# Kernel tuning notes

Hardware: AMD Instinct MI355X
Metric: run time of the kernel (lower is better)

## Reference

```python
"""Hybrid parallel-branch decoder trunk (Griffin-style gated merge of three causal token mixers).

Each of DEPTH layers computes
    h   = RMSNorm(x)
    P   = h @ W_in                     (one combined projection, columns partitioned among all branches)
    yA  = chunked causal spatial gating (gMLP):   u * (tril(W_s) v + b)   per 128-position chunk, 8 groups
    yB  = short gated conv (LFM2 style):          B * conv3_causal(C * x_in), depthwise
    yC  = DSA sparse attention: lightning indexer -> top-k keys per query -> gathered softmax attention
          with a T5 relative-position bias (table shared by all layers)
    each branch y_i *= silu(z_i)       (Mamba-style widening gate)
    m   = sum_i sigmoid(g_i) * (y_i @ P_i)   (per-channel sigmoid gate per branch, D_MODEL wide)
    x   = x + m @ W_o
followed by a final RMSNorm.

Inputs: x (BATCH, SEQ, D_MODEL) float32 and per-layer stacked weights (leading DEPTH axis).
Output: (BATCH, SEQ, D_MODEL).
"""
import math
import jax, jax.numpy as jnp
from jax import lax

D_MODEL = 2048
BATCH = 4
SEQ = 4096
DEPTH = 4

EPS = 1e-6
CHUNK = 128
A_GROUPS = 8
A_WIDTH = 1024
A_GROUP_DIM = A_WIDTH // A_GROUPS
B_WIDTH = 1024
SHORT_CONV = 3
ATTN_HEADS = 8
ATTN_HEAD_DIM = 128
C_WIDTH = ATTN_HEADS * ATTN_HEAD_DIM
IDX_HEADS = 16
IDX_HEAD_DIM = 64
TOPK_MAX = 256
Q_BLOCK = 128
NUM_BUCKETS = 32
MAX_DISTANCE = 128
NEG_INF = -1e30

SECTION_SIZES = (
    A_WIDTH, A_WIDTH, A_WIDTH,
    B_WIDTH, B_WIDTH, B_WIDTH, B_WIDTH,
    C_WIDTH, C_WIDTH, C_WIDTH, C_WIDTH,
    IDX_HEADS * IDX_HEAD_DIM, IDX_HEAD_DIM, IDX_HEADS,
    D_MODEL, D_MODEL, D_MODEL,
)
IN_COLS = 18512


def rmsnorm(x, g):
    xf = x.astype(jnp.float32)
    y = xf * lax.rsqrt(jnp.mean(xf * xf, axis=-1, keepdims=True) + EPS)
    return (y * g.astype(jnp.float32)).astype(x.dtype)


def t5_bucket(dist):
    """Causal T5 bucket of distance t - s >= 0 (int32) -> bucket in [0, NUM_BUCKETS)."""
    n = jnp.maximum(dist, 0)
    max_exact = NUM_BUCKETS // 2
    nf = jnp.maximum(n, 1).astype(jnp.float32)
    large = max_exact + (jnp.log(nf / max_exact) / math.log(MAX_DISTANCE / max_exact)
                         * (NUM_BUCKETS - max_exact)).astype(jnp.int32)
    large = jnp.minimum(large, NUM_BUCKETS - 1)
    return jnp.where(n < max_exact, n, large)


def split_columns(p):
    outs = []
    off = 0
    for size in SECTION_SIZES:
        outs.append(p[..., off:off + size])
        off += size
    return outs


def spatial_gating(u, v, ws, bias):
    """gMLP spatial gating on 128-position chunks, causal within chunk.
    u, v: (B, L, A_WIDTH); ws: (A_GROUPS, CHUNK, CHUNK); bias: (A_GROUPS, CHUNK)."""
    b_, L, _ = v.shape
    n_chunks = L // CHUNK
    mask = jnp.tril(jnp.ones((CHUNK, CHUNK), dtype=bool))
    ws = jnp.where(mask[None], ws, jnp.zeros_like(ws))
    v5 = v.reshape(b_, n_chunks, CHUNK, A_GROUPS, A_GROUP_DIM)
    mixed = jnp.einsum('gts,bnsgc->bntgc', ws, v5) + bias.T[None, None, :, :, None]
    return u * mixed.reshape(b_, L, A_WIDTH)


def short_gated_conv(gate_b, gate_c, x_in, conv_w):
    """B * causal_depthwise_conv3(C * x_in). conv_w: (SHORT_CONV, B_WIDTH)."""
    cx = gate_c * x_in
    conv = lax.conv_general_dilated(
        cx, conv_w[:, None, :].astype(cx.dtype), window_strides=(1,),
        padding=[(SHORT_CONV - 1, 0)], dimension_numbers=('NWC', 'WIO', 'NWC'),
        feature_group_count=B_WIDTH)
    return gate_b * conv


def dsa_attention(q, k, v, iq, ik, iw, rel_bias, topk):
    """DSA: indexer I[t,s] = sum_h w[t,h] relu(q_idx[t,h].k_idx[s]); keep top-k causal keys per query,
    gather them and run softmax attention with T5 relative bias.
    q,k,v: (B, L, C_WIDTH); iq: (B, L, IDX_HEADS*IDX_HEAD_DIM); ik: (B, L, IDX_HEAD_DIM); iw: (B, L, IDX_HEADS)."""
    b_, L, _ = q.shape
    nb = L // Q_BLOCK
    qb_all = q.reshape(b_, nb, Q_BLOCK, ATTN_HEADS, ATTN_HEAD_DIM).swapaxes(0, 1)
    iq_all = iq.reshape(b_, nb, Q_BLOCK, IDX_HEADS, IDX_HEAD_DIM).swapaxes(0, 1)
    iw_all = (iw * (IDX_HEADS ** -0.5 * IDX_HEAD_DIM ** -0.5)).reshape(
        b_, nb, Q_BLOCK, IDX_HEADS).swapaxes(0, 1)
    k4 = k.reshape(b_, L, ATTN_HEADS, ATTN_HEAD_DIM)
    v4 = v.reshape(b_, L, ATTN_HEADS, ATTN_HEAD_DIM)
    key_pos = jnp.arange(L, dtype=jnp.int32)
    starts = jnp.arange(nb, dtype=jnp.int32) * Q_BLOCK
    scale = ATTN_HEAD_DIM ** -0.5
    gather = jax.vmap(lambda tb, ib: tb[ib])

    def block(args):
        qb, iqb, iwb, start = args
        qpos = start + jnp.arange(Q_BLOCK, dtype=jnp.int32)
        rel = jax.nn.relu(jnp.einsum('bqhd,bsd->bqsh', iqb, ik))
        score = jnp.einsum('bqsh,bqh->bqs', rel, iwb).astype(jnp.float32)
        causal = key_pos[None, None, :] <= qpos[None, :, None]
        score = jnp.where(causal, score, NEG_INF)
        _, idx = lax.top_k(score, topk)
        k_sel = gather(k4, idx)
        v_sel = gather(v4, idx)
        dist = qpos[None, :, None] - idx
        bias = rel_bias[t5_bucket(dist)].astype(jnp.float32)
        logits = jnp.einsum('bqhd,bqkhd->bqhk', qb, k_sel).astype(jnp.float32) * scale
        logits = logits + jnp.transpose(bias, (0, 1, 3, 2))
        logits = jnp.where((dist >= 0)[:, :, None, :], logits, NEG_INF)
        p = jax.nn.softmax(logits, axis=-1)
        return jnp.einsum('bqhk,bqkhd->bqhd', p.astype(v_sel.dtype), v_sel)

    out = lax.map(block, (qb_all, iq_all, iw_all, starts))
    return out.swapaxes(0, 1).reshape(b_, L, C_WIDTH)


def setup_inputs(seed: int = 0) -> dict:
    key = jax.random.key(seed)
    ks = jax.random.split(key, 14)
    f32 = jnp.float32
    nrm = lambda k, shape, s: jax.random.normal(k, shape, f32) * s
    return {
        "x": nrm(ks[0], (BATCH, SEQ, D_MODEL), 1.0),
        "norm_g": 1.0 + nrm(ks[1], (DEPTH, D_MODEL), 0.02),
        "w_in": nrm(ks[2], (DEPTH, D_MODEL, IN_COLS), D_MODEL ** -0.5),
        "a_ws": nrm(ks[3], (DEPTH, A_GROUPS, CHUNK, CHUNK), CHUNK ** -0.5),
        "a_b": 1.0 + nrm(ks[4], (DEPTH, A_GROUPS, CHUNK), 0.1),
        "b_conv": nrm(ks[5], (DEPTH, SHORT_CONV, B_WIDTH), SHORT_CONV ** -0.5),
        "p_a": nrm(ks[6], (DEPTH, A_WIDTH, D_MODEL), A_WIDTH ** -0.5),
        "p_b": nrm(ks[7], (DEPTH, B_WIDTH, D_MODEL), B_WIDTH ** -0.5),
        "p_c": nrm(ks[8], (DEPTH, C_WIDTH, D_MODEL), C_WIDTH ** -0.5),
        "w_o": nrm(ks[9], (DEPTH, D_MODEL, D_MODEL), D_MODEL ** -0.5),
        "rel_bias": nrm(ks[10], (NUM_BUCKETS, ATTN_HEADS), 0.5),
        "final_g": 1.0 + nrm(ks[11], (D_MODEL,), 0.02),
    }


def reference(x, norm_g, w_in, a_ws, a_b, b_conv, p_a, p_b, p_c, w_o, rel_bias, final_g):
    L = x.shape[1]
    topk = min(TOPK_MAX, L // 4)
    for l in range(DEPTH):
        h = rmsnorm(x, norm_g[l])
        proj = jnp.einsum('bsd,de->bse', h, w_in[l])
        (a_u, a_v, a_z, b_bg, b_cg, b_x, b_z, c_q, c_k, c_v, c_z,
         i_q, i_k, i_w, g_a, g_b, g_c) = split_columns(proj)
        y_a = spatial_gating(a_u, a_v, a_ws[l], a_b[l]) * jax.nn.silu(a_z)
        y_b = short_gated_conv(b_bg, b_cg, b_x, b_conv[l]) * jax.nn.silu(b_z)
        y_c = dsa_attention(c_q, c_k, c_v, i_q, i_k, i_w, rel_bias, topk) * jax.nn.silu(c_z)
        m = (jax.nn.sigmoid(g_a) * (y_a @ p_a[l])
             + jax.nn.sigmoid(g_b) * (y_b @ p_b[l])
             + jax.nn.sigmoid(g_c) * (y_c @ p_c[l]))
        x = x + m @ w_o[l]
    return rmsnorm(x, final_g)
```

## Files before the change

kernel.hip:

```cpp
#include <hip/hip_runtime.h>
#include <hip/hip_cooperative_groups.h>
#include <cstdio>
#include <cmath>
namespace cg = cooperative_groups;

#ifndef MULTI_LAUNCH
#define MULTI_LAUNCH 0
#endif

#ifndef PROBE_MIX
#define PROBE_MIX 0
#endif
#ifndef PROBE_DUP
#define PROBE_DUP 0
#endif
#define LAS __attribute__((address_space(3)))
typedef unsigned short bf16_t;
typedef short bf16x8 __attribute__((ext_vector_type(8)));
typedef float f32x4 __attribute__((ext_vector_type(4)));
typedef float f32x16 __attribute__((ext_vector_type(16)));
typedef unsigned u32x4 __attribute__((ext_vector_type(4)));
typedef unsigned u32x2 __attribute__((ext_vector_type(2)));

constexpr int DM = 2048, NB = 4, SL = 4096, DEPTH = 4, MT = NB * SL;
// ... 7 lines not shown
constexpr size_t SZ_WTIN1 = (size_t)NP * DM * 2;
constexpr size_t WS_WTPA = WS_WTIN + SZ_WTIN1 * DEPTH;
constexpr size_t SZ_WTP1 = (size_t)DM * 1024 * 2;
constexpr size_t WS_WTPB = WS_WTPA + SZ_WTP1 * DEPTH;
constexpr size_t WS_WTPC = WS_WTPB + SZ_WTP1 * DEPTH;
constexpr size_t WS_WTO = WS_WTPC + SZ_WTP1 * DEPTH;
constexpr size_t SZ_WTO1 = (size_t)DM * DM * 2;
constexpr size_t WS_AWS = WS_WTO + SZ_WTO1 * DEPTH;
constexpr size_t SZ_AWS1 = (size_t)8 * 128 * 128 * 2;
constexpr size_t WS_H = WS_AWS + SZ_AWS1 * DEPTH;
constexpr size_t WS_P = WS_H + (size_t)MT * DM * 2;
constexpr size_t WS_X = WS_P + (size_t)MT * NP * 2;
constexpr size_t WS_YA = WS_X + (size_t)MT * DM * 4;
constexpr size_t WS_YB = WS_YA + (size_t)MT * 1024 * 2;
constexpr size_t WS_YC = WS_YB + (size_t)MT * 1024 * 2;
constexpr size_t WS_T = WS_YC + (size_t)MT * 1024 * 2;
constexpr size_t WS_MM = WS_T + (size_t)MT * DM * 4;
constexpr size_t WS_S = WS_MM + (size_t)MT * DM * 2;
constexpr size_t WS_MASK = WS_S + (size_t)MT * SL * 4;
constexpr size_t WS_VT = WS_MASK + (size_t)MT * 64 * 8;
constexpr size_t WS_BAR = WS_VT + (size_t)MT * 1024 * 2;
constexpr size_t WS_END = WS_BAR + 16384;

constexpr size_t WS_IKF = WS_S;
constexpr int LDS_BYTES = 131072 + 64;

struct Params {
    const float *x, *norm_g, *w_in, *a_ws, *a_b, *b_conv, *p_a, *p_b, *p_c, *w_o, *rel_bias, *final_g;
    float* out;
    unsigned char* ws;
    int ph_lo, ph_hi;
};

__device__ __forceinline__ unsigned cvt_pk_bf16(float lo, float hi) { unsigned r; asm("v_cvt_pk_bf16_f32 %0, %1, %2" : "=v"(r) : "v"(lo), "v"(hi)); return r; }
__device__ __forceinline__ int otid() { int t = __builtin_amdgcn_workitem_id_x(); asm volatile("" : "+v"(t)); return t; }
__device__ __forceinline__ float bf_lo(unsigned w) { return __uint_as_float(w << 16); }
__device__ __forceinline__ float bf_hi(unsigned w) { return __uint_as_float(w & 0xffff0000u); }
__device__ __forceinline__ float bf2f(bf16_t b) { return __uint_as_float(((unsigned)b) << 16); }
__device__ __forceinline__ float fast_exp2(float x) { return __builtin_amdgcn_exp2f(x); }
__device__ __forceinline__ float sigmoidf_(float x) { return __builtin_amdgcn_rcpf(1.0f + __expf(-x)); }
__device__ __forceinline__ float siluf_(float x) { return x * sigmoidf_(x); }

namespace pg8 {
constexpr int BM = 256, BK = 64, HALF = 128, HTB = HALF * BK * 2, STAGE_BYTES = 8 * HTB, NXCD = 8, WGM = 8;
__host__ __device__ __forceinline__ int lds_byte(int r, int c) { const int st = (r >> 4) * 2 + (c >> 5), rr = r & 15, cc = c & 31, ob = rr * 64 + cc * 2; return st * 1024 + (ob ^ (((ob >> 9) & 1) << 5)); }
__host__ __device__ __forceinline__ void stage_rc(int b, int& R, int& C) { const int st = b / 1024, sb = b % 1024, swz = sb ^ (((sb >> 9) & 1) << 5); R = (st >> 1) * 16 + swz / 64; C = (st & 1) * 32 + (swz % 64) / 2; }
__host__ __device__ __forceinline__ int perm32(int rho) { const int n = rho >> 4, i = rho & 15; return 8 * (i >> 2) + 4 * n + (i & 3); }
struct Unit { int pm, pn; };
struct Gemm { const bf16_t* A; const bf16_t* Bt; int M, N, K; };
struct StaticOrder {
    int nM, nN, nwg, G, c;
    __host__ __device__ void init(int M, int N, int G_, int c_) { nM = M / BM; nN = N / BM; nwg = nM * nN; G = G_; c = c_; }
    __host__ __device__ bool next(int i, Unit& u) const {
        const int L = i * G + c; if (L >= nwg) return false;
        const int wgid = (L & 7) * (nwg >> 3) + (L >> 3);
        int gid, within;
        if (nN == 8) { gid = wgid >> 6; within = wgid & 63; } else { gid = wgid / 584; within = wgid - gid * 584; }
        u.pm = gid * 8 + (within & 7); u.pn = within >> 3; return true;
    }
};

template <class Epi>
__device__ __forceinline__ void gemm_phase(LAS unsigned char* lds, const Gemm g, const StaticOrder& S, const Epi& E) {
    const int tid = otid(), wid = __builtin_amdgcn_readfirstlane(tid >> 6), lane = tid & 63, wr = wid >> 2, wc = wid & 3, fr = lane & 15, fq = lane >> 4;
    const int K = g.K, nt = K / BK;
    unsigned voffA[2], voffB[2];
// ... 52 lines not shown
            PG8_LDA(At, 1, 1); PG8_STAGE(PG8_SB(1, 0), b3, voffB); PG8_STAGE(PG8_SB(1, 1), b3 + hstep, voffB); PG8_STAGE(PG8_SA(1, 0), a3, voffA);
            PG8_WAIT_V(8); PG8_WAIT_L(0); PG8_BAR; PG8_MMA(1, 0, At, B0); PG8_MMA(1, 1, At, B1); PG8_BAR; PG8_SCHED;
        }
        if (wr == 0) PG8_BAR;
        E(acc, cur, wr, wc, fr, fq);
        if (!has_next) break;
#pragma unroll
        for (int a = 0; a < 2; ++a)
#pragma unroll
            for (int b = 0; b < 2; ++b)
#pragma unroll
                for (int m = 0; m < 4; ++m)
#pragma unroll
                    for (int n = 0; n < 2; ++n) acc[a][b][m][n] = (f32x4){0.f, 0.f, 0.f, 0.f};
        cur = nxt; cA = nA; cB = nB; ++ui;
        if (wr == 1) PG8_BAR;
    }
    PG8_WAIT_V(0);
    PG8_BAR;
#undef PG8_SA
#undef PG8_SB
#undef PG8_STAGE
#undef PG8_LDA
#undef PG8_LDB
#undef PG8_MMA
#undef PG8_WAIT_V
#undef PG8_WAIT_L
#undef PG8_BAR
#undef PG8_SCHED
}
}

struct EpiAll {
    int mode; bf16_t* O; int ldc; int sig_from; const bf16_t* G; float* T; bf16_t* Mout; const float* Xin; float* Xout; bf16_t* IKF;
    __device__ __forceinline__ void operator()(const f32x4 (&acc)[2][2][4][2], const pg8::Unit& u, int wr, int wc, int fr, int fq) const {
        const int row0 = u.pm * 256 + wr * 64 + fr, col0 = u.pn * 256 + wc * 32 + 8 * fq;
        if (mode == 0) {
            for (int dup_ = 0; dup_ < 1 + ((PROBE_DUP >> 7) & 1); ++dup_)
#pragma unroll
            for (int bj = 0; bj < 2; ++bj) {
                const bool sg = (u.pn * 2 + bj) >= sig_from;
                const int col = col0 + bj * 128;
#pragma unroll
                for (int ai = 0; ai < 2; ++ai)
#pragma unroll
                    for (int m = 0; m < 4; ++m) { const size_t row = (size_t)(row0 + ai * 128 + m * 16);
                        f32x4 v0 = acc[ai][bj][m][0], v1 = acc[ai][bj][m][1];
                        if (sg) {
#pragma unroll
                            for (int j = 0; j < 4; ++j) { v0[j] = sigmoidf_(v0[j]); v1[j] = sigmoidf_(v1[j]); } }
                        u32x4 w; w.x = cvt_pk_bf16(v0[0], v0[1]); w.y = cvt_pk_bf16(v0[2], v0[3]); w.z = cvt_pk_bf16(v1[0], v1[1]); w.w = cvt_pk_bf16(v1[2], v1[3]);
                        *(u32x4*)(O + row * ldc + col) = w;
                        if (col >= IK && col < IK + 64) {
                            const int kg = (col - IK) >> 3;
                            *(u32x4*)(IKF + ((row >> 5) * 4 + (kg >> 1)) * 512 + (((int)row & 31) + 32 * (kg & 1)) * 8) = w; }
                    }
            }
        } else if (mode <= 3) {
            u32x4 gw[2], tw[2], gn[2], tn[2], gm[2], tm[2];
#define EPI_LD(s_, G_, T_) do { const int bj_ = (s_) >> 2, ai_ = ((s_) >> 1) & 1, mb_ = ((s_) & 1) * 2; \
                _Pragma("unroll") for (int mm = 0; mm < 2; ++mm) { const size_t row = (size_t)(row0 + ai_ * 128 + (mb_ + mm) * 16); const int col = col0 + bj_ * 128; \
                    G_[mm] = *(const u32x4*)(G + row * NP + col); if (mode >= 2) T_[mm] = *(const u32x4*)(Mout + row * DM + col); } } while (0)
            EPI_LD(0, gw, tw); EPI_LD(1, gn, tn);
#pragma unroll
            for (int s = 0; s < 8; ++s) { const int bj = s >> 2, ai = (s >> 1) & 1, mb = (s & 1) * 2, col = col0 + bj * 128;
                if (s < 6) EPI_LD(s + 2, gm, tm);
                asm volatile("" ::: "memory");
#pragma unroll
                for (int mm = 0; mm < 2; ++mm) { const int m = mb + mm; const size_t row = (size_t)(row0 + ai * 128 + m * 16);
                    f32x4 v0 = acc[ai][bj][m][0], v1 = acc[ai][bj][m][1];
                    v0[0] *= bf_lo(gw[mm].x); v0[1] *= bf_hi(gw[mm].x); v0[2] *= bf_lo(gw[mm].y); v0[3] *= bf_hi(gw[mm].y);
                    v1[0] *= bf_lo(gw[mm].z); v1[1] *= bf_hi(gw[mm].z); v1[2] *= bf_lo(gw[mm].w); v1[3] *= bf_hi(gw[mm].w);
                    if (mode >= 2) { v0[0] += bf_lo(tw[mm].x); v0[1] += bf_hi(tw[mm].x); v0[2] += bf_lo(tw[mm].y); v0[3] += bf_hi(tw[mm].y);
                        v1[0] += bf_lo(tw[mm].z); v1[1] += bf_hi(tw[mm].z); v1[2] += bf_lo(tw[mm].w); v1[3] += bf_hi(tw[mm].w); }
                    u32x4 w; w.x = cvt_pk_bf16(v0[0], v0[1]); w.y = cvt_pk_bf16(v0[2], v0[3]); w.z = cvt_pk_bf16(v1[0], v1[1]); w.w = cvt_pk_bf16(v1[2], v1[3]);
                    *(u32x4*)(Mout + row * DM + col) = w; }
                asm volatile("" ::: "memory");
#pragma unroll
                for (int mm = 0; mm < 2; ++mm) { gw[mm] = gn[mm]; tw[mm] = tn[mm]; gn[mm] = gm[mm]; tn[mm] = tm[mm]; }
            }
#undef EPI_LD
        } else {
            f32x4 xa[2], xb[2], xan[2], xbn[2];
#define EPI_LD(s_, A_, B_) do { const int bj_ = (s_) >> 2, ai_ = ((s_) >> 1) & 1, mb_ = ((s_) & 1) * 2; \
                _Pragma("unroll") for (int mm = 0; mm < 2; ++mm) { const size_t o = (size_t)(row0 + ai_ * 128 + (mb_ + mm) * 16) * DM + col0 + bj_ * 128; \
                    A_[mm] = *(const f32x4*)(Xin + o); B_[mm] = *(const f32x4*)(Xin + o + 4); } } while (0)
            EPI_LD(0, xa, xb);
#pragma unroll
            for (int s = 0; s < 8; ++s) { const int bj = s >> 2, ai = (s >> 1) & 1, mb = (s & 1) * 2;
                if (s < 7) EPI_LD(s + 1, xan, xbn);
                asm volatile("" ::: "memory");
#pragma unroll
                for (int mm = 0; mm < 2; ++mm) { const size_t o = (size_t)(row0 + ai * 128 + (mb + mm) * 16) * DM + col0 + bj * 128;
                    *(f32x4*)(Xout + o) = xa[mm] + acc[ai][bj][mb + mm][0]; *(f32x4*)(Xout + o + 4) = xb[mm] + acc[ai][bj][mb + mm][1]; }
                asm volatile("" ::: "memory");
// ... 60 lines not shown
        f32x4 v[2];
        if (first < cnt) tcvt_load(src, ld_src, (first / ntn) * 64, (first % ntn) * 64, mode, v);
        for (int j = first; j < cnt; j += nb) {
            const int kt = j / ntn, nt = j % ntn;
            tcvt_lds_write(v, tile);
            __syncthreads();
            if (j + nb < cnt) tcvt_load(src, ld_src, ((j + nb) / ntn) * 64, ((j + nb) % ntn) * 64, mode, v);
            tcvt_store(dst, K, kt * 64, nt * 64, tile);
            __syncthreads();
        }
        base += cnt;
    }
}

__device__ __forceinline__ void phase_prep(const Params& p, unsigned char* smem) {
    float* tile = (float*)smem;
    const int bid = blockIdx.x, nb = gridDim.x;
    convert_layer(p, tile, 0, bid, nb);
    { bf16_t* aw = (bf16_t*)(p.ws + WS_AWS); const int n = DEPTH * 8 * 128 * 128;
      for (int i = bid * 512 + otid(); i < n; i += nb * 512) { const int s = i & 127, t = (i >> 7) & 127; const float v = (s <= t) ? p.a_ws[i] : 0.f; aw[i] = (bf16_t)(cvt_pk_bf16(v, 0.f) & 0xffffu); } }
    rmsnorm_rows(p.x, p.norm_g, (bf16_t*)(p.ws + WS_H), nullptr);
}

__device__ __forceinline__ void isel_item(const Params& p, int item, unsigned char* smem) {
    const bf16_t* P = (const bf16_t*)(p.ws + WS_P); unsigned long long* MK = (unsigned long long*)(p.ws + WS_MASK);
    unsigned* SU = (unsigned*)smem;
    const int tid = otid(), lane = tid & 63, w = __builtin_amdgcn_readfirstlane(tid >> 6), hh = lane >> 5, l31 = lane & 31;
    const int b = item >> 9, t0 = (((item >> 8) & 1) ? 511 - (item & 255) : (item & 255)) * 8;
    const int nkt = ((t0 + 7) >> 5) + 1;
    {
        bf16x8 Af[4][4]; float wv[4][16];
        const int qq = (l31 >> 2) & 1, hd = (l31 & 3) + 4 * (l31 >> 3);
#pragma unroll
        for (int rt = 0; rt < 4; ++rt) { const bf16_t* bp = P + (size_t)(b * SL + t0 + 2 * rt + qq) * NP + IQ + hd * 64 + hh * 8;
#pragma unroll
            for (int ks = 0; ks < 4; ++ks) Af[rt][ks] = *(const bf16x8*)(bp + ks * 16);
            const u32x4* wp = (const u32x4*)(P + (size_t)(b * SL + t0 + 2 * rt + hh) * NP + IW);
            const u32x4 w0 = wp[0], w1 = wp[1];
            const float sc = 1.0f / 32.0f;
            wv[rt][0] = bf_lo(w0.x) * sc; wv[rt][1] = bf_hi(w0.x) * sc; wv[rt][2] = bf_lo(w0.y) * sc; wv[rt][3] = bf_hi(w0.y) * sc;
            wv[rt][4] = bf_lo(w0.z) * sc; wv[rt][5] = bf_hi(w0.z) * sc; wv[rt][6] = bf_lo(w0.w) * sc; wv[rt][7] = bf_hi(w0.w) * sc;
            wv[rt][8] = bf_lo(w1.x) * sc; wv[rt][9] = bf_hi(w1.x) * sc; wv[rt][10] = bf_lo(w1.y) * sc; wv[rt][11] = bf_hi(w1.y) * sc;
            wv[rt][12] = bf_lo(w1.z) * sc; wv[rt][13] = bf_hi(w1.z) * sc; wv[rt][14] = bf_lo(w1.w) * sc; wv[rt][15] = bf_hi(w1.w) * sc; }
        const bf16_t* kb = (const bf16_t*)(p.ws + WS_IKF) + (size_t)(b * (SL / 32)) * 2048 + lane * 8;
        bf16x8 Bf[4];
        if (w < nkt) {
#pragma unroll
            for (int ks = 0; ks < 4; ++ks) Bf[ks] = *(const bf16x8*)(kb + (size_t)w * 2048 + ks * 512);
        }
        for (int j = w; j < nkt; j += 8) {
            f32x16 acc[4];
#pragma unroll
            for (int rt = 0; rt < 4; ++rt) acc[rt] = (f32x16){};
#pragma unroll
            for (int ks = 0; ks < 4; ++ks)
#pragma unroll
                for (int rt = 0; rt < 4; ++rt) acc[rt] = __builtin_amdgcn_mfma_f32_32x32x16_bf16(Af[rt][ks], Bf[ks], acc[rt], 0, 0, 0);
            if (j + 8 < nkt) {
#pragma unroll
                for (int ks = 0; ks < 4; ++ks) Bf[ks] = *(const bf16x8*)(kb + (size_t)(j + 8) * 2048 + ks * 512);
            }
            const int key = 32 * j + l31;
#pragma unroll
            for (int rt = 0; rt < 4; ++rt) {
                float sv = 0.f;
#pragma unroll
                for (int q = 0; q < 16; ++q) sv += wv[rt][q] * fmaxf(acc[rt][q], 0.f);
                const int qi = 2 * rt + hh;
                const unsigned bits = __float_as_uint(sv);
                const unsigned uu = bits ^ ((bits >> 31) ? 0xffffffffu : 0x80000000u);
// ... 54 lines not shown
#pragma unroll
                for (int bb = 0; bb < 7; ++bb) cnt += __popcll(__ballot((cl >> bb) & 1)) << bb;
                if (cnt >= 256) { T = cand; if (cnt == 256) { exact = true; break; } }
            }
            if (!exact) { int cgt = 0;
#pragma unroll
                for (int j = 0; j < 64; ++j) cgt += __popcll(__ballot(u[j] > T));
                need = 256 - cgt; }
        }
        unsigned long long myw = 0;
        if (exact) {
#pragma unroll
            for (int j = 0; j < 64; ++j) { const unsigned long long m = __ballot(u[j] >= T); if (lane == j) myw = m; }
        } else {
#pragma unroll
            for (int j = 0; j < 64; ++j) {
                const unsigned long long gt = __ballot(u[j] > T); unsigned long long eq = __ballot(u[j] == T);
                while (__popcll(eq) > need) eq &= ~(1ull << (63 - __clzll(eq)));
                need -= __popcll(eq);
                const unsigned long long m = gt | eq; if (lane == j) myw = m; }
        }
        MK[(size_t)q * 64 + lane] = myw;
    }
    __syncthreads();
}

__device__ __forceinline__ void sgu_item(const Params& p, int layer, int item, unsigned char* smem) {
    const bf16_t* P = (const bf16_t*)(p.ws + WS_P); bf16_t* YA = (bf16_t*)(p.ws + WS_YA);
    const bf16_t* aws = (const bf16_t*)(p.ws + WS_AWS + SZ_AWS1 * layer);
    const int tid = otid(), lane = tid & 63, w = tid >> 6, hh = lane >> 5, l31 = lane & 31;
    const int b = item >> 8, n = (item >> 3) & 31, g = item & 7, tok0 = b * SL + n * 128;
#pragma unroll
    for (int i = 0; i < 4; ++i) { const int ch = tid + 512 * i, c8 = ch >> 7, s = ch & 127;
        const u32x4 v = *(const u32x4*)(P + (size_t)(tok0 + s) * NP + AV + g * 128 + c8 * 8);
        unsigned char* d = smem + (c8 * 8) * 272 + s * 2;
        *(bf16_t*)(d + 0 * 272) = (bf16_t)(v.x & 0xffff); *(bf16_t*)(d + 1 * 272) = (bf16_t)(v.x >> 16);
        *(bf16_t*)(d + 2 * 272) = (bf16_t)(v.y & 0xffff); *(bf16_t*)(d + 3 * 272) = (bf16_t)(v.y >> 16);
        *(bf16_t*)(d + 4 * 272) = (bf16_t)(v.z & 0xffff); *(bf16_t*)(d + 5 * 272) = (bf16_t)(v.z >> 16);
        *(bf16_t*)(d + 6 * 272) = (bf16_t)(v.w & 0xffff); *(bf16_t*)(d + 7 * 272) = (bf16_t)(v.w >> 16); }
    __syncthreads();
    const int tt = w & 3, cp = w >> 2, t = 32 * tt + l31, tok = tok0 + t;
    const float bias = p.a_b[(size_t)(layer * 8 + g) * 128 + t];
    const bf16_t* wsrow = aws + ((size_t)g * 128 + t) * 128 + hh * 8;
#pragma unroll
    for (int ci = 0; ci < 2; ++ci) {
        const int ct = cp * 2 + ci;
        f32x16 acc = {};
        for (int ks = 0; ks < 2 * (tt + 1); ++ks) {
            const bf16x8 A = *(const bf16x8*)(smem + (32 * ct + l31) * 272 + (ks * 16 + hh * 8) * 2);
            const bf16x8 Bv = *(const bf16x8*)(wsrow + ks * 16);
            acc = __builtin_amdgcn_mfma_f32_32x32x16_bf16(A, Bv, acc, 0, 0, 0);
        }
#pragma unroll
        for (int q4 = 0; q4 < 4; ++q4) {
            const int c = g * 128 + 32 * ct + 8 * q4 + 4 * hh;
            const u32x2 u4 = *(const u32x2*)(P + (size_t)tok * NP + AU + c), z4 = *(const u32x2*)(P + (size_t)tok * NP + AZ + c);
            const float y0 = bf_lo(u4.x) * (acc[4 * q4 + 0] + bias) * siluf_(bf_lo(z4.x));
            const float y1 = bf_hi(u4.x) * (acc[4 * q4 + 1] + bias) * siluf_(bf_hi(z4.x));
            const float y2 = bf_lo(u4.y) * (acc[4 * q4 + 2] + bias) * siluf_(bf_lo(z4.y));
            const float y3 = bf_hi(u4.y) * (acc[4 * q4 + 3] + bias) * siluf_(bf_hi(z4.y));
            u32x2 o; o.x = cvt_pk_bf16(y0, y1); o.y = cvt_pk_bf16(y2, y3);
            *(u32x2*)(YA + (size_t)tok * 1024 + c) = o;
        }
    }
    __syncthreads();
}

__device__ __forceinline__ void vt_item(const Params& p, int item, unsigned char* smem) {
    const bf16_t* P = (const bf16_t*)(p.ws + WS_P); bf16_t* VT = (bf16_t*)(p.ws + WS_VT);
    const int tid = otid();
    const int b = item >> 9, h = (item >> 6) & 7, st = item & 63;
#pragma unroll
    for (int i = 0; i < 2; ++i) { const int ch = tid + 512 * i, d8 = ch >> 6, s = ch & 63;
        const u32x4 v = *(const u32x4*)(P + (size_t)(b * SL + st * 64 + s) * NP + CV + h * 128 + d8 * 8);
        unsigned char* d = smem + (d8 * 8) * 144 + s * 2;
        *(bf16_t*)(d + 0 * 144) = (bf16_t)(v.x & 0xffff); *(bf16_t*)(d + 1 * 144) = (bf16_t)(v.x >> 16);
        *(bf16_t*)(d + 2 * 144) = (bf16_t)(v.y & 0xffff); *(bf16_t*)(d + 3 * 144) = (bf16_t)(v.y >> 16);
        *(bf16_t*)(d + 4 * 144) = (bf16_t)(v.z & 0xffff); *(bf16_t*)(d + 5 * 144) = (bf16_t)(v.z >> 16);
        *(bf16_t*)(d + 6 * 144) = (bf16_t)(v.w & 0xffff); *(bf16_t*)(d + 7 * 144) = (bf16_t)(v.w >> 16); }
    __syncthreads();
#pragma unroll
    for (int i = 0; i < 2; ++i) { const int ch = tid + 512 * i, d = ch >> 3, c16 = ch & 7;
        const u32x4 v = *(const u32x4*)(smem + d * 144 + c16 * 16);
        *(u32x4*)(VT + ((size_t)((b * 8 + h) * 128 + d)) * SL + st * 64 + c16 * 8) = v; }
    __syncthreads();
}

__device__ __forceinline__ void conv_item(const Params& p, int layer, int item) {
    const bf16_t* P = (const bf16_t*)(p.ws + WS_P); bf16_t* YB = (bf16_t*)(p.ws + WS_YB);
    const float* cw = p.b_conv + (size_t)layer * 3 * 1024;
    const int tid = otid();
#pragma unroll
    for (int i = 0; i < 4; ++i) {
        const int idx = tid + 512 * i, tk = idx >> 7, c = (idx & 127) * 8, tok = item * 16 + tk, tpos = tok & (SL - 1);
        const bf16_t* row = P + (size_t)tok * NP;
        const u32x4 bg = *(const u32x4*)(row + BB + c), zz = *(const u32x4*)(row + BZ + c);
        const u32x4 c0 = *(const u32x4*)(row + BC + c), x0 = *(const u32x4*)(row + BX + c);
        u32x4 c1 = (u32x4){0, 0, 0, 0}, x1 = c1, c2 = c1, x2 = c1;
        if (tpos >= 1) { c1 = *(const u32x4*)(row - NP + BC + c); x1 = *(const u32x4*)(row - NP + BX + c); }
        if (tpos >= 2) { c2 = *(const u32x4*)(row - 2 * NP + BC + c); x2 = *(const u32x4*)(row - 2 * NP + BX + c); }
        float y[8];
#pragma unroll
        for (int e = 0; e < 8; ++e) {
            const int wi = e >> 1; const bool hi = e & 1;
            const unsigned bgw = bg[wi], zw = zz[wi], c0w = c0[wi], x0w = x0[wi], c1w = c1[wi], x1w = x1[wi], c2w = c2[wi], x2w = x2[wi];
            const float fb = hi ? bf_hi(bgw) : bf_lo(bgw), fz = hi ? bf_hi(zw) : bf_lo(zw);
            const float a0 = (hi ? bf_hi(c0w) : bf_lo(c0w)) * (hi ? bf_hi(x0w) : bf_lo(x0w));
            const float a1 = (hi ? bf_hi(c1w) : bf_lo(c1w)) * (hi ? bf_hi(x1w) : bf_lo(x1w));
            const float a2 = (hi ? bf_hi(c2w) : bf_lo(c2w)) * (hi ? bf_hi(x2w) : bf_lo(x2w));
            const float cv = cw[2048 + c + e] * a0 + cw[1024 + c + e] * a1 + cw[c + e] * a2;
            y[e] = fb * cv * siluf_(fz);
        }
        u32x4 o; o.x = cvt_pk_bf16(y[0], y[1]); o.y = cvt_pk_bf16(y[2], y[3]); o.z = cvt_pk_bf16(y[4], y[5]); o.w = cvt_pk_bf16(y[6], y[7]);
        *(u32x4*)(YB + (size_t)tok * 1024 + c) = o;
    }
}

__device__ __forceinline__ void phase_mixprep(const Params& p, int layer, unsigned char* smem) {
    constexpr int nI = 2048, nA = 1024, nV = 2048, nC = 1024;
    for (int j = blockIdx.x; j < nI + nA + nV + nC; j += gridDim.x) {
        if (j < nI) { for (int d = 0; d < 1 + ((PROBE_MIX >> 0) & 1); ++d) isel_item(p, j, smem); }
        else if (j < nI + nA) { for (int d = 0; d < 1 + ((PROBE_MIX >> 1) & 1); ++d) sgu_item(p, layer, j - nI, smem); }
        else if (j < nI + nA + nV) { for (int d = 0; d < 1 + ((PROBE_MIX >> 2) & 1); ++d) vt_item(p, j - nI - nA, smem); }
        else { for (int d = 0; d < 1 + ((PROBE_MIX >> 3) & 1); ++d) conv_item(p, layer, j - nI - nA - nV); }
    }
}

__device__ __forceinline__ int swap23(int i) { return (i & ~12) | ((i & 4) << 1) | ((i & 8) >> 1); }

__device__ __forceinline__ void phase_attn(const Params& p, unsigned char* smem) {
    const bf16_t* P = (const bf16_t*)(p.ws + WS_P); const bf16_t* VT = (const bf16_t*)(p.ws + WS_VT); bf16_t* YC = (bf16_t*)(p.ws + WS_YC);
    const unsigned long long* MK = (const unsigned long long*)(p.ws + WS_MASK);
    const int tid = otid(), lane = tid & 63, w = __builtin_amdgcn_readfirstlane(tid >> 6), hh = lane >> 5, l31 = lane & 31;
    constexpr int STG = 32768, KOFF = 0, VOFF = 16384;
    LAS unsigned char* lds = (LAS unsigned char*)smem;
    float* biasL = (float*)(smem + 3 * STG);
    constexpr float LOG2E = 1.4426950408889634f;
    const float sc = 0.08838834764831845f * LOG2E;
    int kro[2], vro[4];
#pragma unroll
    for (int c2 = 0; c2 < 2; ++c2) kro[c2] = (32 * c2 + swap23(l31)) * 256;
    const int krx = swap23(l31) & 15;
    const int vrx = (l31 >> 1) & 7;
#define ATT_WAIT_V(n) asm volatile("s_waitcnt vmcnt(" #n ")" ::: "memory")
#define ATT_ISSUE(kt_, stg_) do { const char* kg_ = (const char*)Kg + (size_t)(kt_) * 64 * NP * 2; const char* vg_ = (const char*)Vg + (size_t)(kt_) * 128; \
        int li_ = lane; asm volatile("" : "+v"(li_)); \
        _Pragma("unroll") for (int i_ = 0; i_ < 2; ++i_) { const int n_ = w + 8 * i_; \
            const int kr_ = 4 * n_ + (li_ >> 4), kc_ = (li_ & 15) ^ (kr_ & 15); const unsigned kgo_ = (unsigned)(kr_ * NP * 2 + kc_ * 16); \
            const int vd_ = 8 * n_ + (li_ >> 3), vc_ = (li_ & 7) ^ ((vd_ >> 1) & 7); const unsigned vgo_ = (unsigned)(vd_ * SL * 2 + vc_ * 16); \
            __builtin_amdgcn_global_load_lds((const unsigned*)(kg_ + kgo_), (LAS unsigned*)(lds + (stg_) * STG + KOFF + n_ * 1024), 16, 0, 0); \
            __builtin_amdgcn_global_load_lds((const unsigned*)(vg_ + vgo_), (LAS unsigned*)(lds + (stg_) * STG + VOFF + n_ * 1024), 16, 0, 0); } } while (0)
    for (int item = blockIdx.x; item < 256; item += gridDim.x) {
        const int bh = (item & 7) + 8 * (item >> 6), pr = (item >> 3) & 7, b = bh >> 3, h = bh & 7;
        __syncthreads();
        if (tid < 129) { int bk = tid; if (tid >= 16) { bk = 16 + (int)(logf((float)tid * 0.0625f) / 2.0794415416798357f * 16.0f); bk = bk > 31 ? 31 : bk; } if (tid >= 128) bk = 31;
            biasL[tid] = (p.rel_bias[bk * 8 + h] - p.rel_bias[31 * 8 + h]) * LOG2E; }
        __syncthreads();
        const bf16_t* Kg = P + (size_t)(b * SL) * NP + CK + h * 128;
        const bf16_t* Vg = VT + (size_t)((b * 8 + h) * 128) * SL;
        for (int si = 0; si < 2; ++si) {
            const int qt = si ? pr : 15 - pr, q0 = qt * 256, tq = q0 + 32 * w + l31, tokq = b * SL + tq;
            const int nkt = (q0 + 256) >> 6, wlast = (q0 + 32 * w + 31) >> 6;
            bf16x8 Qf[8];
#pragma unroll
            for (int ks = 0; ks < 8; ++ks) { const u32x4 q4 = *(const u32x4*)(P + (size_t)tokq * NP + CQ + h * 128 + ks * 16 + hh * 8);
                u32x4 qs; qs.x = cvt_pk_bf16(bf_lo(q4.x) * sc, bf_hi(q4.x) * sc); qs.y = cvt_pk_bf16(bf_lo(q4.y) * sc, bf_hi(q4.y) * sc);
                qs.z = cvt_pk_bf16(bf_lo(q4.z) * sc, bf_hi(q4.z) * sc); qs.w = cvt_pk_bf16(bf_lo(q4.w) * sc, bf_hi(q4.w) * sc);
                __builtin_memcpy(&Qf[ks], &qs, 16); }
            const unsigned long long* mrow = MK + (size_t)tokq * 64;
            unsigned long long mnext = mrow[0];
            ATT_WAIT_V(0);
            ATT_ISSUE(0, 0);
            ATT_ISSUE(1, 1);
            f32x16 O[4];
#pragma unroll
            for (int dt = 0; dt < 4; ++dt) O[dt] = (f32x16){};
            float mrun = -1e30f, lsum = 0.f;
            int stg = 0;
            for (int kt = 0; kt < nkt; ++kt) {
                ATT_WAIT_V(4);
                __builtin_amdgcn_s_barrier();
                const unsigned long long mw = mnext;
                if (kt + 1 <= wlast) mnext = mrow[kt + 1];
                { const int k2 = (kt + 2 < nkt) ? kt + 2 : nkt - 1; const int s2 = (stg + 2 >= 3) ? stg - 1 : stg + 2; ATT_ISSUE(k2, s2); }
                if (kt <= wlast) {
                    LAS const unsigned char* Kc = lds + stg * STG + KOFF; LAS const unsigned char* Vc = lds + stg * STG + VOFF;
                    f32x16 sa[2];
#pragma unroll
                    for (int c2 = 0; c2 < 2; ++c2) {
                        sa[c2] = (f32x16){};
#pragma unroll
                        for (int ks = 0; ks < 8; ++ks) sa[c2] = __builtin_amdgcn_mfma_f32_32x32x16_bf16(*(LAS const bf16x8*)(Kc + kro[c2] + (((2 * ks + hh) ^ krx) << 4)), Qf[ks], sa[c2], 0, 0, 0);
                    }
                    const bool far = ((q0 + 32 * w) - (64 * kt + 63)) >= 128;
                    const int dist0 = tq - (64 * kt + 8 * hh);
                    const unsigned mlo = ((unsigned)mw) >> (8 * hh), mhi = ((unsigned)(mw >> 32)) >> (8 * hh);
                    if (!far) {
#pragma unroll
// ... 15 lines not shown
#pragma unroll
                        for (int r = 0; r < 16; ++r) {
                            const int e = __builtin_amdgcn_sbfe((int)(c2 ? mhi : mlo), 16 * (r >> 3) + (r & 7), 1);
                            const float pv = __uint_as_float(__float_as_uint(fast_exp2(sa[c2][r] - mnew)) & (unsigned)e);
                            sa[c2][r] = pv; ps += pv; }
                    lsum = lsum * alpha + ps;
                    if (grow) {
#pragma unroll
                        for (int dt = 0; dt < 4; ++dt) O[dt] *= alpha;
                    }
#pragma unroll
                    for (int c2 = 0; c2 < 2; ++c2)
#pragma unroll
                        for (int c = 0; c < 2; ++c) {
                            u32x4 pw; pw.x = cvt_pk_bf16(sa[c2][8 * c + 0], sa[c2][8 * c + 1]); pw.y = cvt_pk_bf16(sa[c2][8 * c + 2], sa[c2][8 * c + 3]);
                            pw.z = cvt_pk_bf16(sa[c2][8 * c + 4], sa[c2][8 * c + 5]); pw.w = cvt_pk_bf16(sa[c2][8 * c + 6], sa[c2][8 * c + 7]);
                            bf16x8 Pf; __builtin_memcpy(&Pf, &pw, 16);
                            const int vch = ((4 * c2 + 2 * c + hh) ^ vrx) << 4;
#pragma unroll
                            for (int dt = 0; dt < 4; ++dt) O[dt] = __builtin_amdgcn_mfma_f32_32x32x16_bf16(*(LAS const bf16x8*)(Vc + (32 * dt + l31) * 128 + vch), Pf, O[dt], 0, 0, 0);
                        }
                }
                stg = (stg == 2) ? 0 : stg + 1;
            }
            ATT_WAIT_V(0);
            __builtin_amdgcn_s_barrier();
            lsum += __shfl_xor(lsum, 32);
            const float inv = 1.0f / lsum;
#pragma unroll
            for (int dt = 0; dt < 4; ++dt)
#pragma unroll
                for (int q4 = 0; q4 < 4; ++q4) {
                    const int d = h * 128 + 32 * dt + 8 * q4 + 4 * hh;
                    const u32x2 z4 = *(const u32x2*)(P + (size_t)tokq * NP + CZ + d);
                    const float y0 = O[dt][4 * q4 + 0] * inv * siluf_(bf_lo(z4.x)), y1 = O[dt][4 * q4 + 1] * inv * siluf_(bf_hi(z4.x));
                    const float y2 = O[dt][4 * q4 + 2] * inv * siluf_(bf_lo(z4.y)), y3 = O[dt][4 * q4 + 3] * inv * siluf_(bf_hi(z4.y));
                    u32x2 o; o.x = cvt_pk_bf16(y0, y1); o.y = cvt_pk_bf16(y2, y3);
                    *(u32x2*)(YC + (size_t)tokq * 1024 + d) = o;
                }
        }
    }
#undef ATT_WAIT_V
#undef ATT_ISSUE
}

#define XB_TMO      128
#define XB_XCNT(j)  (256  + 64 * (j))
#define XB_XSUB(j)  (1280 + 64 * (j))
#define XB_XGEN(j)  (2304 + 64 * (j))
#define XB_TOP      3328
#define XB_TOPGEN   3392
#define XCD_BAR_WORDS 3456
#define XB_SPIN_CAP (1u << 18)
__device__ __forceinline__ unsigned xb_ld(unsigned* p)              { return __hip_atomic_load(p, __ATOMIC_RELAXED, __HIP_MEMORY_SCOPE_AGENT); }
__device__ __forceinline__ unsigned xb_add(unsigned* p, unsigned v) { return __hip_atomic_fetch_add(p, v, __ATOMIC_RELAXED, __HIP_MEMORY_SCOPE_AGENT); }
__device__ __forceinline__ unsigned xb_xcc_id() { return (unsigned)__builtin_amdgcn_s_getreg((3 << 11) | 20) & 0xFu; }
#define XB_SPIN(cond, bar) do { unsigned _sp = 0; while (cond) { __builtin_amdgcn_s_sleep(1); \
    if ((++_sp & 255u) == 0u) { if (xb_ld(&(bar)[XB_TMO])) break; if (_sp > XB_SPIN_CAP) { atomicAdd(&(bar)[XB_TMO], 1u); break; } } } } while (0)
struct XcdBarrier { unsigned* bar; unsigned x; volatile LAS unsigned* st; };
__device__ __forceinline__ XcdBarrier xcd_barrier_post(unsigned* bar, volatile LAS unsigned* st) {
    XcdBarrier b; b.bar = bar; b.x = xb_xcc_id(); b.st = st;
    if (__builtin_amdgcn_workitem_id_x() == 0) (void)xb_add(&bar[XB_XCNT(b.x)], 1u);
    return b;
}
__device__ __forceinline__ void xcd_barrier_complete(unsigned* bar, unsigned x, unsigned& nloc, unsigned& nx) {
    const unsigned G = gridDim.x;
    unsigned sum, cnt, mine, sp = 0u;
// ... 10 lines not shown
__device__ __forceinline__ void xcd_barrier(const XcdBarrier& b) {
    asm volatile("s_waitcnt vmcnt(0)" ::: "memory");
    __syncthreads();
    if (__builtin_amdgcn_workitem_id_x() == 0) {
        unsigned* bar = b.bar;
        __builtin_amdgcn_s_waitcnt(0);
        unsigned nloc = b.st[0], nx = b.st[1];
        if (nloc == 0u) { xcd_barrier_complete(bar, b.x, nloc, nx); b.st[0] = nloc; b.st[1] = nx; }
        const unsigned old = xb_add(&bar[XB_XSUB(b.x)], 1u);
        const unsigned gen = old / nloc;
        if (old + 1u == (gen + 1u) * nloc) {
            __builtin_amdgcn_fence(__ATOMIC_RELEASE, "agent");
            asm volatile("s_waitcnt vmcnt(0)" ::: "memory");
            const unsigned og = xb_add(&bar[XB_TOP], 1u);
            const unsigned tg = og / nx;
            if (og + 1u == (tg + 1u) * nx) xb_add(&bar[XB_TOPGEN], 1u);
            else XB_SPIN(xb_ld(&bar[XB_TOPGEN]) == tg, bar);
            __builtin_amdgcn_fence(__ATOMIC_ACQUIRE, "agent");
            xb_add(&bar[XB_XGEN(b.x)], 1u);
            asm volatile("s_waitcnt vmcnt(0)" ::: "memory");
        } else {
            XB_SPIN(xb_ld(&bar[XB_XGEN(b.x)]) == gen, bar);
            __builtin_amdgcn_fence(__ATOMIC_ACQUIRE, "agent");
            asm volatile("s_waitcnt vmcnt(0)" ::: "memory");
        }
    }
    __syncthreads();
}

__device__ __forceinline__ void gemm_call(const Params& p, int layer, int sub, int rep, unsigned char* smem) {
    LAS unsigned char* lds = (LAS unsigned char*)smem;
    bf16_t* H = (bf16_t*)(p.ws + WS_H); bf16_t* P = (bf16_t*)(p.ws + WS_P); float* X = (float*)(p.ws + WS_X);
    pg8::Gemm g; EpiAll E; pg8::StaticOrder S;
    E.O = P; E.ldc = NP; E.IKF = (bf16_t*)(p.ws + WS_IKF); E.sig_from = GA / 128; E.T = (float*)(p.ws + WS_T); E.Mout = (bf16_t*)(p.ws + WS_MM); E.Xin = (layer == 0) ? p.x : X; E.Xout = X; E.G = P + GA + rep * DM;
    g.M = MT;
    if (sub == 0) { g.A = H; g.Bt = (const bf16_t*)(p.ws + WS_WTIN + SZ_WTIN1 * layer); g.N = NP; g.K = DM; E.mode = 0; }
    else if (sub == 4) { g.A = (const bf16_t*)(p.ws + WS_YA + (size_t)rep * MT * 1024 * 2); g.Bt = (const bf16_t*)(p.ws + WS_WTPA + SZ_WTP1 * DEPTH * rep + SZ_WTP1 * layer); g.N = DM; g.K = 1024; E.mode = 1 + rep; }
    else { g.A = (const bf16_t*)(p.ws + WS_MM); g.Bt = (const bf16_t*)(p.ws + WS_WTO + SZ_WTO1 * layer); g.N = DM; g.K = DM; E.mode = 4; }
    S.init(MT, g.N, gridDim.x, blockIdx.x);
    pg8::gemm_phase(lds, g, S, E);
    __syncthreads();
}

#if MULTI_LAUNCH
__global__ void __launch_bounds__(512, 2) k_prep(Params p) { extern __shared__ __attribute__((aligned(16))) unsigned char smem[]; phase_prep(p, smem); }
__global__ void __launch_bounds__(512, 2) k_gemm(Params p, int layer, int sub, int rep) { extern __shared__ __attribute__((aligned(16))) unsigned char smem[]; gemm_call(p, layer, sub, rep, smem); }
__global__ void __launch_bounds__(512, 2) k_mix(Params p, int layer) { extern __shared__ __attribute__((aligned(16))) unsigned char smem[]; phase_mixprep(p, layer, smem); }
__global__ void __launch_bounds__(512, 2) k_attn(Params p) { extern __shared__ __attribute__((aligned(16))) unsigned char smem[]; phase_attn(p, smem); }
__global__ void __launch_bounds__(512, 2) k_norm(Params p, int layer) {
    float* X = (float*)(p.ws + WS_X);
    if (layer + 1 < DEPTH) rmsnorm_rows(X, p.norm_g + (size_t)(layer + 1) * DM, (bf16_t*)(p.ws + WS_H), nullptr);
    else rmsnorm_rows(X, p.final_g, nullptr, p.out);
}
#else
__global__ void __launch_bounds__(512, 2) fwd_megakernel(Params p) {
    extern __shared__ __attribute__((aligned(16))) unsigned char smem[];
    cg::grid_group grid = cg::this_grid();
    const int lo = p.ph_lo, hi = p.ph_hi;
    volatile LAS unsigned* xbst = (volatile LAS unsigned*)((LAS unsigned char*)smem + 131072);
    if (__builtin_amdgcn_workitem_id_x() == 0) { xbst[0] = 0u; xbst[1] = 0u; }
    __syncthreads();
    const XcdBarrier xbar = xcd_barrier_post((unsigned*)(p.ws + WS_BAR), xbst);
#define IN(k) (lo <= (k) && (k) < hi)
#define SEAM(k) do { if (IN(k) && IN((k) + 1)) { if ((k) == 0) grid.sync(); else xcd_barrier(xbar); } } while (0)
    for (int dup = 0; dup < 1 + ((PROBE_DUP >> 5) & 1); ++dup) { if (IN(0)) { phase_prep(p, smem); }
    SEAM(0); }
    for (int layer = 0; layer < DEPTH; ++layer) {
// ... 78 lines not shown
```

Baseline: 8.664 ms.

## Store projection buffer P in 256x256 tiled layout instead of row-major

Changes the storage of the combined input-projection output P from row-major (row stride NP) to blocked 256x256 tiles, each contiguous 64K elements, through a pidx helper. Every producer and consumer is updated to use it: the GEMM epilogue, the indexer, spatial gating, short conv, attention K/Q/Z loads and the gate loads in later epilogues. The aim is to make each GEMM tile write a contiguous region and to improve locality for column-slice reads, reducing TLB and channel pressure from the very wide NP stride. The cost is extra index arithmetic, and row-wise reads that cross tile columns now touch separate 128KB blocks.

Result: no change. 8.603 ms (-0.7%).

```diff
diff --git a/kernel.hip b/kernel.hip
--- a/kernel.hip
+++ b/kernel.hip
@@ -63,6 +63,7 @@
     int ph_lo, ph_hi;
 };
 
+__device__ __forceinline__ size_t pidx(int tok, int col) { return ((size_t)((tok >> 8) * (NP / 256) + (col >> 8)) << 16) + (size_t)(((tok & 255) << 8) + (col & 255)); }
 __device__ __forceinline__ unsigned cvt_pk_bf16(float lo, float hi) { unsigned r; asm("v_cvt_pk_bf16_f32 %0, %1, %2" : "=v"(r) : "v"(lo), "v"(hi)); return r; }
 __device__ __forceinline__ int otid() { int t = __builtin_amdgcn_workitem_id_x(); asm volatile("" : "+v"(t)); return t; }
 __device__ __forceinline__ float bf_lo(unsigned w) { return __uint_as_float(w << 16); }
@@ -181,7 +182,7 @@
 }
 
 struct EpiAll {
-    int mode; bf16_t* O; int ldc; int sig_from; const bf16_t* G; float* T; bf16_t* Mout; const float* Xin; float* Xout; bf16_t* IKF;
+    int mode; bf16_t* O; int ldc; int sig_from; int gcol0; float* T; bf16_t* Mout; const float* Xin; float* Xout; bf16_t* IKF;
     __device__ __forceinline__ void operator()(const f32x4 (&acc)[2][2][4][2], const pg8::Unit& u, int wr, int wc, int fr, int fq) const {
         const int row0 = u.pm * 256 + wr * 64 + fr, col0 = u.pn * 256 + wc * 32 + 8 * fq;
         if (mode == 0) {
@@ -199,7 +200,7 @@
 #pragma unroll
                             for (int j = 0; j < 4; ++j) { v0[j] = sigmoidf_(v0[j]); v1[j] = sigmoidf_(v1[j]); } }
                         u32x4 w; w.x = cvt_pk_bf16(v0[0], v0[1]); w.y = cvt_pk_bf16(v0[2], v0[3]); w.z = cvt_pk_bf16(v1[0], v1[1]); w.w = cvt_pk_bf16(v1[2], v1[3]);
-                        *(u32x4*)(O + row * ldc + col) = w;
+                        *(u32x4*)(O + pidx((int)row, col)) = w;
                         if (col >= IK && col < IK + 64) {
                             const int kg = (col - IK) >> 3;
                             *(u32x4*)(IKF + ((row >> 5) * 4 + (kg >> 1)) * 512 + (((int)row & 31) + 32 * (kg & 1)) * 8) = w; }
@@ -209,7 +210,7 @@
             u32x4 gw[2], tw[2], gn[2], tn[2], gm[2], tm[2];
 #define EPI_LD(s_, G_, T_) do { const int bj_ = (s_) >> 2, ai_ = ((s_) >> 1) & 1, mb_ = ((s_) & 1) * 2; \
                 _Pragma("unroll") for (int mm = 0; mm < 2; ++mm) { const size_t row = (size_t)(row0 + ai_ * 128 + (mb_ + mm) * 16); const int col = col0 + bj_ * 128; \
-                    G_[mm] = *(const u32x4*)(G + row * NP + col); if (mode >= 2) T_[mm] = *(const u32x4*)(Mout + row * DM + col); } } while (0)
+                    G_[mm] = *(const u32x4*)(O + pidx((int)row, gcol0 + col)); if (mode >= 2) T_[mm] = *(const u32x4*)(Mout + row * DM + col); } } while (0)
             EPI_LD(0, gw, tw); EPI_LD(1, gn, tn);
 #pragma unroll
             for (int s = 0; s < 8; ++s) { const int bj = s >> 2, ai = (s >> 1) & 1, mb = (s & 1) * 2, col = col0 + bj * 128;
@@ -336,10 +337,10 @@
         bf16x8 Af[4][4]; float wv[4][16];
         const int qq = (l31 >> 2) & 1, hd = (l31 & 3) + 4 * (l31 >> 3);
 #pragma unroll
-        for (int rt = 0; rt < 4; ++rt) { const bf16_t* bp = P + (size_t)(b * SL + t0 + 2 * rt + qq) * NP + IQ + hd * 64 + hh * 8;
+        for (int rt = 0; rt < 4; ++rt) { const bf16_t* bp = P + pidx(b * SL + t0 + 2 * rt + qq, IQ + hd * 64 + hh * 8);
 #pragma unroll
             for (int ks = 0; ks < 4; ++ks) Af[rt][ks] = *(const bf16x8*)(bp + ks * 16);
-            const u32x4* wp = (const u32x4*)(P + (size_t)(b * SL + t0 + 2 * rt + hh) * NP + IW);
+            const u32x4* wp = (const u32x4*)(P + pidx(b * SL + t0 + 2 * rt + hh, IW));
             const u32x4 w0 = wp[0], w1 = wp[1];
             const float sc = 1.0f / 32.0f;
             wv[rt][0] = bf_lo(w0.x) * sc; wv[rt][1] = bf_hi(w0.x) * sc; wv[rt][2] = bf_lo(w0.y) * sc; wv[rt][3] = bf_hi(w0.y) * sc;
@@ -460,7 +461,7 @@
     const int b = item >> 8, n = (item >> 3) & 31, g = item & 7, tok0 = b * SL + n * 128;
 #pragma unroll
     for (int i = 0; i < 4; ++i) { const int ch = tid + 512 * i, c8 = ch >> 7, s = ch & 127;
-        const u32x4 v = *(const u32x4*)(P + (size_t)(tok0 + s) * NP + AV + g * 128 + c8 * 8);
+        const u32x4 v = *(const u32x4*)(P + pidx(tok0 + s, AV + g * 128 + c8 * 8));
         unsigned char* d = smem + (c8 * 8) * 272 + s * 2;
         *(bf16_t*)(d + 0 * 272) = (bf16_t)(v.x & 0xffff); *(bf16_t*)(d + 1 * 272) = (bf16_t)(v.x >> 16);
         *(bf16_t*)(d + 2 * 272) = (bf16_t)(v.y & 0xffff); *(bf16_t*)(d + 3 * 272) = (bf16_t)(v.y >> 16);
@@ -482,7 +483,7 @@
 #pragma unroll
         for (int q4 = 0; q4 < 4; ++q4) {
             const int c = g * 128 + 32 * ct + 8 * q4 + 4 * hh;
-            const u32x2 u4 = *(const u32x2*)(P + (size_t)tok * NP + AU + c), z4 = *(const u32x2*)(P + (size_t)tok * NP + AZ + c);
+            const u32x2 u4 = *(const u32x2*)(P + pidx(tok, AU + c)), z4 = *(const u32x2*)(P + pidx(tok, AZ + c));
             const float y0 = bf_lo(u4.x) * (acc[4 * q4 + 0] + bias) * siluf_(bf_lo(z4.x));
             const float y1 = bf_hi(u4.x) * (acc[4 * q4 + 1] + bias) * siluf_(bf_hi(z4.x));
             const float y2 = bf_lo(u4.y) * (acc[4 * q4 + 2] + bias) * siluf_(bf_lo(z4.y));
@@ -500,7 +501,7 @@
     const int b = item >> 9, h = (item >> 6) & 7, st = item & 63;
 #pragma unroll
     for (int i = 0; i < 2; ++i) { const int ch = tid + 512 * i, d8 = ch >> 6, s = ch & 63;
-        const u32x4 v = *(const u32x4*)(P + (size_t)(b * SL + st * 64 + s) * NP + CV + h * 128 + d8 * 8);
+        const u32x4 v = *(const u32x4*)(P + pidx(b * SL + st * 64 + s, CV + h * 128 + d8 * 8));
         unsigned char* d = smem + (d8 * 8) * 144 + s * 2;
         *(bf16_t*)(d + 0 * 144) = (bf16_t)(v.x & 0xffff); *(bf16_t*)(d + 1 * 144) = (bf16_t)(v.x >> 16);
         *(bf16_t*)(d + 2 * 144) = (bf16_t)(v.y & 0xffff); *(bf16_t*)(d + 3 * 144) = (bf16_t)(v.y >> 16);
@@ -521,12 +522,11 @@
 #pragma unroll
     for (int i = 0; i < 4; ++i) {
         const int idx = tid + 512 * i, tk = idx >> 7, c = (idx & 127) * 8, tok = item * 16 + tk, tpos = tok & (SL - 1);
-        const bf16_t* row = P + (size_t)tok * NP;
-        const u32x4 bg = *(const u32x4*)(row + BB + c), zz = *(const u32x4*)(row + BZ + c);
-        const u32x4 c0 = *(const u32x4*)(row + BC + c), x0 = *(const u32x4*)(row + BX + c);
+        const u32x4 bg = *(const u32x4*)(P + pidx(tok, BB + c)), zz = *(const u32x4*)(P + pidx(tok, BZ + c));
+        const u32x4 c0 = *(const u32x4*)(P + pidx(tok, BC + c)), x0 = *(const u32x4*)(P + pidx(tok, BX + c));
         u32x4 c1 = (u32x4){0, 0, 0, 0}, x1 = c1, c2 = c1, x2 = c1;
-        if (tpos >= 1) { c1 = *(const u32x4*)(row - NP + BC + c); x1 = *(const u32x4*)(row - NP + BX + c); }
-        if (tpos >= 2) { c2 = *(const u32x4*)(row - 2 * NP + BC + c); x2 = *(const u32x4*)(row - 2 * NP + BX + c); }
+        if (tpos >= 1) { c1 = *(const u32x4*)(P + pidx(tok - 1, BC + c)); x1 = *(const u32x4*)(P + pidx(tok - 1, BX + c)); }
+        if (tpos >= 2) { c2 = *(const u32x4*)(P + pidx(tok - 2, BC + c)); x2 = *(const u32x4*)(P + pidx(tok - 2, BX + c)); }
         float y[8];
 #pragma unroll
         for (int e = 0; e < 8; ++e) {
@@ -571,12 +571,12 @@
     const int krx = swap23(l31) & 15;
     const int vrx = (l31 >> 1) & 7;
 #define ATT_WAIT_V(n) asm volatile("s_waitcnt vmcnt(" #n ")" ::: "memory")
-#define ATT_ISSUE(kt_, stg_) do { const char* kg_ = (const char*)Kg + (size_t)(kt_) * 64 * NP * 2; const char* vg_ = (const char*)Vg + (size_t)(kt_) * 128; \
+#define ATT_ISSUE(kt_, stg_) do { const char* vg_ = (const char*)Vg + (size_t)(kt_) * 128; \
         int li_ = lane; asm volatile("" : "+v"(li_)); \
         _Pragma("unroll") for (int i_ = 0; i_ < 2; ++i_) { const int n_ = w + 8 * i_; \
-            const int kr_ = 4 * n_ + (li_ >> 4), kc_ = (li_ & 15) ^ (kr_ & 15); const unsigned kgo_ = (unsigned)(kr_ * NP * 2 + kc_ * 16); \
+            const int kr_ = 4 * n_ + (li_ >> 4), kc_ = (li_ & 15) ^ (kr_ & 15); const char* kga_ = (const char*)(P + pidx(b * SL + (kt_) * 64 + kr_, CK + h * 128 + kc_ * 8)); \
             const int vd_ = 8 * n_ + (li_ >> 3), vc_ = (li_ & 7) ^ ((vd_ >> 1) & 7); const unsigned vgo_ = (unsigned)(vd_ * SL * 2 + vc_ * 16); \
-            __builtin_amdgcn_global_load_lds((const unsigned*)(kg_ + kgo_), (LAS unsigned*)(lds + (stg_) * STG + KOFF + n_ * 1024), 16, 0, 0); \
+            __builtin_amdgcn_global_load_lds((const unsigned*)(kga_), (LAS unsigned*)(lds + (stg_) * STG + KOFF + n_ * 1024), 16, 0, 0); \
             __builtin_amdgcn_global_load_lds((const unsigned*)(vg_ + vgo_), (LAS unsigned*)(lds + (stg_) * STG + VOFF + n_ * 1024), 16, 0, 0); } } while (0)
     for (int item = blockIdx.x; item < 256; item += gridDim.x) {
         const int bh = (item & 7) + 8 * (item >> 6), pr = (item >> 3) & 7, b = bh >> 3, h = bh & 7;
@@ -584,14 +584,13 @@
         if (tid < 129) { int bk = tid; if (tid >= 16) { bk = 16 + (int)(logf((float)tid * 0.0625f) / 2.0794415416798357f * 16.0f); bk = bk > 31 ? 31 : bk; } if (tid >= 128) bk = 31;
             biasL[tid] = (p.rel_bias[bk * 8 + h] - p.rel_bias[31 * 8 + h]) * LOG2E; }
         __syncthreads();
-        const bf16_t* Kg = P + (size_t)(b * SL) * NP + CK + h * 128;
         const bf16_t* Vg = VT + (size_t)((b * 8 + h) * 128) * SL;
         for (int si = 0; si < 2; ++si) {
             const int qt = si ? pr : 15 - pr, q0 = qt * 256, tq = q0 + 32 * w + l31, tokq = b * SL + tq;
             const int nkt = (q0 + 256) >> 6, wlast = (q0 + 32 * w + 31) >> 6;
             bf16x8 Qf[8];
 #pragma unroll
-            for (int ks = 0; ks < 8; ++ks) { const u32x4 q4 = *(const u32x4*)(P + (size_t)tokq * NP + CQ + h * 128 + ks * 16 + hh * 8);
+            for (int ks = 0; ks < 8; ++ks) { const u32x4 q4 = *(const u32x4*)(P + pidx(tokq, CQ + h * 128 + ks * 16 + hh * 8));
                 u32x4 qs; qs.x = cvt_pk_bf16(bf_lo(q4.x) * sc, bf_hi(q4.x) * sc); qs.y = cvt_pk_bf16(bf_lo(q4.y) * sc, bf_hi(q4.y) * sc);
                 qs.z = cvt_pk_bf16(bf_lo(q4.z) * sc, bf_hi(q4.z) * sc); qs.w = cvt_pk_bf16(bf_lo(q4.w) * sc, bf_hi(q4.w) * sc);
                 __builtin_memcpy(&Qf[ks], &qs, 16); }
@@ -673,7 +672,7 @@
 #pragma unroll
                 for (int q4 = 0; q4 < 4; ++q4) {
                     const int d = h * 128 + 32 * dt + 8 * q4 + 4 * hh;
-                    const u32x2 z4 = *(const u32x2*)(P + (size_t)tokq * NP + CZ + d);
+                    const u32x2 z4 = *(const u32x2*)(P + pidx(tokq, CZ + d));
                     const float y0 = O[dt][4 * q4 + 0] * inv * siluf_(bf_lo(z4.x)), y1 = O[dt][4 * q4 + 1] * inv * siluf_(bf_hi(z4.x));
                     const float y2 = O[dt][4 * q4 + 2] * inv * siluf_(bf_lo(z4.y)), y3 = O[dt][4 * q4 + 3] * inv * siluf_(bf_hi(z4.y));
                     u32x2 o; o.x = cvt_pk_bf16(y0, y1); o.y = cvt_pk_bf16(y2, y3);
@@ -750,7 +749,7 @@
     LAS unsigned char* lds = (LAS unsigned char*)smem;
     bf16_t* H = (bf16_t*)(p.ws + WS_H); bf16_t* P = (bf16_t*)(p.ws + WS_P); float* X = (float*)(p.ws + WS_X);
     pg8::Gemm g; EpiAll E; pg8::StaticOrder S;
-    E.O = P; E.ldc = NP; E.IKF = (bf16_t*)(p.ws + WS_IKF); E.sig_from = GA / 128; E.T = (float*)(p.ws + WS_T); E.Mout = (bf16_t*)(p.ws + WS_MM); E.Xin = (layer == 0) ? p.x : X; E.Xout = X; E.G = P + GA + rep * DM;
+    E.O = P; E.ldc = NP; E.IKF = (bf16_t*)(p.ws + WS_IKF); E.sig_from = GA / 128; E.T = (float*)(p.ws + WS_T); E.Mout = (bf16_t*)(p.ws + WS_MM); E.Xin = (layer == 0) ? p.x : X; E.Xout = X; E.gcol0 = GA + rep * DM;
     g.M = MT;
     if (sub == 0) { g.A = H; g.Bt = (const bf16_t*)(p.ws + WS_WTIN + SZ_WTIN1 * layer); g.N = NP; g.K = DM; E.mode = 0; }
     else if (sub == 4) { g.A = (const bf16_t*)(p.ws + WS_YA + (size_t)rep * MT * 1024 * 2); g.Bt = (const bf16_t*)(p.ws + WS_WTPA + SZ_WTP1 * DEPTH * rep + SZ_WTP1 * layer); g.N = DM; g.K = 1024; E.mode = 1 + rep; }
```
